# Performance work log

Measured on AMD Instinct MI355X. Metric: run time of the kernel, lower is better.

## Reference

```python
import math
import jax, jax.numpy as jnp
from jax import lax

D_MODEL = 1024
BATCH = 32
SEQ = 256
DEPTH = 2
DEC_BATCH = 8
DEC_SEQ = 1024
PAST_LEN = 256

GRID_W = 64
HEAD_DIM = 64
N_Q_HEADS = 8
N_KV_HEADS = 2
Q_PER_KV = N_Q_HEADS // N_KV_HEADS
ATTN_WIDTH = N_Q_HEADS * HEAD_DIM
KV_WIDTH = N_KV_HEADS * HEAD_DIM
FOURIER_WIDTH = D_MODEL // 4
FOURIER_GROUPS = 4
FOURIER_GROUP_DIM = FOURIER_WIDTH // FOURIER_GROUPS
HYENA_WIDTH = D_MODEL // 4
HYENA_ORDER = 2
HYENA_PROJ = (HYENA_ORDER + 1) * HYENA_WIDTH
SHORT_CONV = 3
HYENA_EMB_DIM = 33
HYENA_BANDS = (HYENA_EMB_DIM - 1) // 2
HYENA_FILTER_WIDTH = 64
HYENA_MIN_DECAY = 3.07
HYENA_MAX_DECAY = 15.35
MIX_WIDTH = FOURIER_WIDTH + HYENA_WIDTH + ATTN_WIDTH
IN_WIDTH = FOURIER_WIDTH + HYENA_PROJ + ATTN_WIDTH + 2 * KV_WIDTH
WINDOW = 128
BLOCK = 128
ROPE_BASE = 10000.0
D_FF = 2816
N_SUB = 3
RMS_EPS = 1e-6


F32 = jnp.float32


def rmsnorm(x, g):
    xf = x.astype(F32)
    y = xf * lax.rsqrt(jnp.mean(xf * xf, axis=-1, keepdims=True) + RMS_EPS)
    return (y * g.astype(F32)).astype(x.dtype)


def modulation(cvec, w, b):
    m = jax.nn.silu(cvec) @ w + b
    return m.reshape(m.shape[0], 1, N_SUB, 3, D_MODEL)


def swiglu(h, wg, wu, wd):
    return (jax.nn.silu(h @ wg) * (h @ wu)) @ wd


def fourier_mix(u):
    b, n, _ = u.shape
    uf = u.astype(F32).reshape(b, n, FOURIER_GROUPS, FOURIER_GROUP_DIM)
    y = jnp.fft.fft2(uf, axes=(1, 3), norm='ortho').real
    return y.reshape(b, n, FOURIER_WIDTH).astype(u.dtype)


def short_conv(x, w):
    n = x.shape[1]
    pad = SHORT_CONV // 2
    xp = jnp.pad(x, ((0, 0), (pad, pad), (0, 0)))
    return sum(xp[:, i:i + n] * w[i] for i in range(SHORT_CONV))


def hyena_filters(n, w1, b1, w2, b2, w3, freq, decay):
    d = jnp.arange(n, dtype=F32)
    t = jnp.linspace(0.0, 1.0, n, dtype=F32)[:, None]
    f = jnp.linspace(1e-4, HYENA_BANDS - 1, HYENA_BANDS, dtype=F32)
    ang = (2.0 * math.pi / n) * d[:, None] * f[None, :]
    feats = jnp.concatenate([t, jnp.cos(ang), -jnp.sin(ang)], axis=-1)
    fr = freq.astype(F32)
    h = jnp.sin(fr * (feats @ w1.astype(F32) + b1.astype(F32)))
    h = jnp.sin(fr * (h @ w2.astype(F32) + b2.astype(F32)))
    h = (h @ w3.astype(F32)).reshape(n, 2, HYENA_ORDER, HYENA_WIDTH)
    window = jnp.exp(-t[:, :, None] * jnp.abs(decay.astype(F32))[None])
    h = h * window[:, None]
    fwd, bwd = h[:, 0], h[:, 1]
    return jnp.concatenate([fwd, jnp.zeros_like(fwd[:1]), bwd[:0:-1]], axis=0)


def fft_long_conv(u, k, bias):
    n = u.shape[1]
    uf = jnp.fft.rfft(u.astype(F32), n=2 * n, axis=1)
    kf = jnp.fft.rfft(k, n=2 * n, axis=0)
    y = jnp.fft.irfft(uf * kf[None], n=2 * n, axis=1)[:, :n] / (2 * n)
    return (y + u.astype(F32) * bias.astype(F32)).astype(u.dtype)


def hyena_mix(u, conv_w, w1, b1, w2, b2, w3, freq, decay, bias):
    z = short_conv(u, conv_w)
    v, g1, g2 = jnp.split(z, HYENA_ORDER + 1, axis=-1)
    k = hyena_filters(u.shape[1], w1, b1, w2, b2, w3, freq, decay)
    z = g1 * fft_long_conv(v, k[:, 0], bias[0])
    return g2 * fft_long_conv(z, k[:, 1], bias[1])


def rope_half(x, ang):
    c = jnp.cos(ang)[None, :, None, :]
    s = jnp.sin(ang)[None, :, None, :]
    x1, x2 = jnp.split(x.astype(F32), 2, axis=-1)
    return jnp.concatenate([x1 * c - x2 * s, x2 * c + x1 * s], axis=-1)


def axial_rope(x):
    n = x.shape[1]
    rows = n // GRID_W
    row = jnp.repeat(jnp.arange(rows, dtype=F32), GRID_W)
    col = jnp.tile(jnp.arange(GRID_W, dtype=F32), rows)
    half = HEAD_DIM // 2
    inv = ROPE_BASE ** (-jnp.arange(0, half, 2, dtype=F32) / half)
    xr, xc = jnp.split(x, 2, axis=-1)
    out = jnp.concatenate([rope_half(xr, row[:, None] * inv[None]),
                           rope_half(xc, col[:, None] * inv[None])], axis=-1)
    return out.astype(x.dtype)


def latent_attention(q, k, v, ck, cv, sink):
    b, n = q.shape[:2]
    nb = n // BLOCK
    c_len = ck.shape[1]
    scale = HEAD_DIM ** -0.5
    qb = q.reshape(b, nb, BLOCK, N_KV_HEADS, Q_PER_KV, HEAD_DIM)
    pad = ((0, 0), (BLOCK, BLOCK), (0, 0), (0, 0))
    kb = jnp.pad(k, pad).reshape(b, nb + 2, BLOCK, N_KV_HEADS, HEAD_DIM)
    vb = jnp.pad(v, pad).reshape(b, nb + 2, BLOCK, N_KV_HEADS, HEAD_DIM)
    band = lambda t: jnp.concatenate([t[:, :-2], t[:, 1:-1], t[:, 2:]], axis=2)
    kband, vband = band(kb), band(vb)
    qi = jnp.arange(BLOCK)
    kj = jnp.arange(3 * BLOCK)
    blk = jnp.arange(nb)
    rel = kj[None, :] - BLOCK - qi[:, None]
    kpos = (blk[:, None] - 1) * BLOCK + kj[None, :]
    valid = (jnp.abs(rel) <= WINDOW)[None] & ((kpos >= 0) & (kpos < n))[:, None, :]
    s_loc = jnp.einsum('bnqhgd,bnshd->bnhgqs', qb, kband, preferred_element_type=F32) * scale
    s_loc = jnp.where(valid[None, :, None, None], s_loc, -jnp.inf)
    s_ctx = jnp.einsum('bnqhgd,bchd->bnhgqc', qb, ck, preferred_element_type=F32) * scale
    s_sink = jnp.broadcast_to(sink.astype(F32).reshape(N_KV_HEADS, Q_PER_KV)[None, None, :, :, None, None],
                              s_loc.shape[:-1] + (1,))
    p = jax.nn.softmax(jnp.concatenate([s_loc, s_ctx, s_sink], axis=-1), axis=-1)
    s_w = 3 * BLOCK
    o = (jnp.einsum('bnhgqs,bnshd->bnqhgd', p[..., :s_w].astype(v.dtype), vband)
         + jnp.einsum('bnhgqc,bchd->bnqhgd', p[..., s_w:s_w + c_len].astype(cv.dtype), cv))
    return o.reshape(b, n, ATTN_WIDTH)


def context_attention(q, k, v, sink):
    b, c_len = q.shape[:2]
    nq = c_len // BLOCK
    scale = HEAD_DIM ** -0.5
    qb = q.reshape(b, nq, BLOCK, N_KV_HEADS, Q_PER_KV, HEAD_DIM).transpose(1, 0, 2, 3, 4, 5)
    sink_col = sink.astype(F32).reshape(N_KV_HEADS, Q_PER_KV)

    def one_block(qblk):
        s = jnp.einsum('bqhgd,bchd->bhgqc', qblk, k, preferred_element_type=F32) * scale
        s_sink = jnp.broadcast_to(sink_col[None, :, :, None, None], s.shape[:-1] + (1,))
        p = jax.nn.softmax(jnp.concatenate([s, s_sink], axis=-1), axis=-1)[..., :c_len]
        return jnp.einsum('bhgqc,bchd->bqhgd', p.astype(v.dtype), v)

    o = lax.map(one_block, qb)
    return o.transpose(1, 0, 2, 3, 4, 5).reshape(b, c_len, ATTN_WIDTH)


def trunk_layer(x, m, latent, ctx_k, ctx_v, g, wg, wu, wd, w_in, w_out, conv_w,
                f_w1, f_b1, f_w2, f_b2, f_w3, f_freq, decay, hbias, sink):
    b, n, _ = x.shape
    h = rmsnorm(x, g[0]) * (1 + m[:, :, 0, 1]) + m[:, :, 0, 0]
    x = x + 0.5 * m[:, :, 0, 2] * rmsnorm(swiglu(h, wg[0], wu[0], wd[0]), g[1])
    h = rmsnorm(x, g[2]) * (1 + m[:, :, 1, 1]) + m[:, :, 1, 0]
    p = h @ w_in
    o1 = FOURIER_WIDTH
    o2 = o1 + HYENA_PROJ
    o3 = o2 + ATTN_WIDTH
    o4 = o3 + KV_WIDTH
    y_f = fourier_mix(p[..., :o1])
    y_h = hyena_mix(p[..., o1:o2], conv_w, f_w1, f_b1, f_w2, f_b2, f_w3, f_freq, decay, hbias)
    q = p[..., o2:o3].reshape(b, n, N_Q_HEADS, HEAD_DIM)
    k = p[..., o3:o4].reshape(b, n, N_KV_HEADS, HEAD_DIM)
    v = p[..., o4:].reshape(b, n, N_KV_HEADS, HEAD_DIM)
    if latent:
        y_a = latent_attention(axial_rope(q), axial_rope(k), v, ctx_k, ctx_v, sink)
    else:
        y_a = context_attention(q, k, v, sink)
    y = jnp.concatenate([y_f, y_h, y_a], axis=-1) @ w_out
    x = x + m[:, :, 1, 2] * rmsnorm(y, g[3])
    h = rmsnorm(x, g[4]) * (1 + m[:, :, 2, 1]) + m[:, :, 2, 0]
    x = x + 0.5 * m[:, :, 2, 2] * rmsnorm(swiglu(h, wg[1], wu[1], wd[1]), g[5])
    return x, k, v


def setup_inputs(seed: int = 0) -> dict:
    key = jax.random.key(seed)
    ks = jax.random.split(key, 24)
    nrm = lambda k, shape, s: jax.random.normal(k, shape, F32) * s
    kv_cache_shape = (DEC_BATCH, DEPTH, PAST_LEN, N_KV_HEADS, HEAD_DIM)
    return {
        'x_prompt': nrm(ks[0], (BATCH, SEQ, D_MODEL), 1.0),
        'x_sample': nrm(ks[1], (DEC_BATCH, DEC_SEQ, D_MODEL), 1.0),
        'cache_k': nrm(ks[2], kv_cache_shape, 1.0),
        'cache_v': nrm(ks[3], kv_cache_shape, 1.0),
        'c': nrm(ks[4], (DEC_BATCH, D_MODEL), 1.0),
        'c_ctx': nrm(ks[5], (D_MODEL,), 1.0),
        'w_mod': nrm(ks[6], (DEPTH, D_MODEL, 3 * N_SUB * D_MODEL), 0.5 * D_MODEL ** -0.5),
        'b_mod': nrm(ks[7], (DEPTH, 3 * N_SUB * D_MODEL), 0.02),
        'norm_g': 1.0 + nrm(ks[8], (DEPTH, 2 * N_SUB, D_MODEL), 0.05),
        'ffn_w_gate': nrm(ks[9], (DEPTH, 2, D_MODEL, D_FF), D_MODEL ** -0.5),
        'ffn_w_up': nrm(ks[10], (DEPTH, 2, D_MODEL, D_FF), D_MODEL ** -0.5),
        'ffn_w_down': nrm(ks[11], (DEPTH, 2, D_FF, D_MODEL), D_FF ** -0.5),
        'w_in': nrm(ks[12], (DEPTH, D_MODEL, IN_WIDTH), D_MODEL ** -0.5),
        'w_out': nrm(ks[13], (DEPTH, MIX_WIDTH, D_MODEL), MIX_WIDTH ** -0.5),
        'hyena_conv_w': nrm(ks[14], (DEPTH, SHORT_CONV, HYENA_PROJ), SHORT_CONV ** -0.5),
        'hyena_f_w1': nrm(ks[15], (DEPTH, HYENA_EMB_DIM, HYENA_FILTER_WIDTH), HYENA_EMB_DIM ** -0.5),
# ... rest of the reference not shown
```

## Files before the change

### kernel.hip

```cpp
#include <hip/hip_runtime.h>
#include <hip/hip_cooperative_groups.h>
#include <cstdio>
namespace cg = cooperative_groups;

#define LAS __attribute__((address_space(3)))
#ifndef DUP_PA
#define DUP_PA 1
#endif
#ifndef DUP_PB
#define DUP_PB 1
#endif
#ifndef DUP_PC
#define DUP_PC 1
#endif
#ifndef DUP_PD
#define DUP_PD 1
#endif
#ifndef DUP_HY
#define DUP_HY 1
#endif
#ifndef DUP_AT
#define DUP_AT 1
#endif
#ifndef DUP_GEMM
// ... 563 lines not shown
template <int MODE>
__device__ void phase_row(const Params& p, int lpost, int spost, int lpre, int spre) {
    const int tid_ = opaque_tid(); const int lane = tid_ & 63, wv = tid_ >> 6;
    const float* mod = (const float*)(p.ws + OFF_MOD);
    const bf16_t* Y = (const bf16_t*)(p.ws + OFF_Y); const float* ssq = (const float*)(p.ws + OFF_SSQ);
    bf16_t* H = (bf16_t*)(p.ws + OFF_H);
    const float factor = (spost == 1) ? 1.0f : 0.5f;
    const int stride = gridDim.x * 8;
    for (int row0 = blockIdx.x * 8 + wv; row0 < NTOK; row0 += 2 * stride) {
        f32x4 x[2][4]; u32x2 yv[2][4]; f32x4 sq[2][4]; int bc[2]; bool ok[2];
#pragma unroll
        for (int q = 0; q < 2; ++q) {
            const int row = row0 + q * stride; ok[q] = row < NTOK; const int rw = ok[q] ? row : row0;
            bc[q] = rw < NCTX ? 0 : 1 + ((rw - NCTX) >> 10);
            if (MODE == 0) { const float* src = rw < NCTX ? p.in[0] + (size_t)rw * D : p.in[1] + (size_t)(rw - NCTX) * D;
#pragma unroll
                for (int j = 0; j < 4; ++j) x[q][j] = *(const f32x4*)(src + j * 256 + lane * 4); }
            else {
#pragma unroll
                for (int j = 0; j < 4; ++j) { x[q][j] = *(const f32x4*)(p.out + (size_t)rw * D + j * 256 + lane * 4); yv[q][j] = *(const u32x2*)(Y + (size_t)rw * D + j * 256 + lane * 4); }
                const f32x4* sp = (const f32x4*)(ssq + (size_t)rw * 16);
#pragma unroll
                for (int j = 0; j < 4; ++j) sq[q][j] = sp[j];
            }
        }
#pragma unroll
        for (int q = 0; q < 2; ++q) {
            const int row = row0 + q * stride;
            if (!ok[q]) continue;
            float* xr = p.out + (size_t)row * D;
            if (MODE != 0) {
                float tot = 0.f;
#pragma unroll
                for (int j = 0; j < 4; ++j) tot += (sq[q][j][0] + sq[q][j][1]) + (sq[q][j][2] + sq[q][j][3]);
                const float rstd = rsqrtf(tot * (1.0f / 1024.0f) + EPS) * factor;
                const float* gate = mod + ((size_t)lpost * 9 + bc[q]) * 9216 + spost * 3072 + 2048;
                const float* gp = p.in[8] + (lpost * 6 + 2 * spost + 1) * 1024;
#pragma unroll
                for (int j = 0; j < 4; ++j) { const int c = j * 256 + lane * 4;
                    const f32x4 gt = *(const f32x4*)(gate + c), gg = *(const f32x4*)(gp + c);
                    x[q][j][0] += gt[0] * gg[0] * rstd * __uint_as_float(yv[q][j].x << 16);
                    x[q][j][1] += gt[1] * gg[1] * rstd * __uint_as_float(yv[q][j].x & 0xFFFF0000u);
                    x[q][j][2] += gt[2] * gg[2] * rstd * __uint_as_float(yv[q][j].y << 16);
                    x[q][j][3] += gt[3] * gg[3] * rstd * __uint_as_float(yv[q][j].y & 0xFFFF0000u); }
            }
#pragma unroll
            for (int j = 0; j < 4; ++j) *(f32x4*)(xr + j * 256 + lane * 4) = x[q][j];
            if (MODE != 2) {
                float s = 0.f;
#pragma unroll
                for (int j = 0; j < 4; ++j) s += x[q][j][0] * x[q][j][0] + x[q][j][1] * x[q][j][1] + x[q][j][2] * x[q][j][2] + x[q][j][3] * x[q][j][3];
#pragma unroll
                for (int o = 32; o >= 1; o >>= 1) s += __shfl_xor(s, o);
                const float rs = rsqrtf(s * (1.0f / 1024.0f) + EPS);
                const float* mb = mod + ((size_t)lpre * 9 + bc[q]) * 9216 + spre * 3072;
                const float* gp = p.in[8] + (lpre * 6 + 2 * spre) * 1024;
#pragma unroll
                for (int j = 0; j < 4; ++j) { const int c = j * 256 + lane * 4;
                    const f32x4 sh = *(const f32x4*)(mb + c), scl = *(const f32x4*)(mb + 1024 + c), gg = *(const f32x4*)(gp + c);
                    f32x4 hh;
#pragma unroll
                    for (int e = 0; e < 4; ++e) hh[e] = x[q][j][e] * rs * gg[e] * (1.0f + scl[e]) + sh[e];
                    u32x2 w; w.x = pk_bf16(hh[0], hh[1]); w.y = pk_bf16(hh[2], hh[3]);
                    *(u32x2*)(H + (size_t)row * D + c) = w; }
            }
        }
    }
}

constexpr int AT_KROWB = 144;
constexpr int AT_VROWB_A = 784, AT_VROWB_B = 528;
constexpr int AT_OFF_V = 320 * AT_KROWB;
struct AttnState { f32x16 O0, O1; float m, lsum; };
template <bool MASK>
__device__ __forceinline__ void attn_tiles(AttnState& st, const bf16x8 (&qf)[4], const LAS unsigned char* Kl, const LAS unsigned char* Vl, int vrowb, int t0, int t1, int dk0, int r, int h) {
    for (int t = t0; t < t1; ++t) {
        const LAS unsigned char* kp = Kl + (t * 32 + r) * AT_KROWB + h * 16;
        bf16x8 kf[4];
#pragma unroll
        for (int kk = 0; kk < 4; ++kk) kf[kk] = *(const LAS bf16x8*)(kp + kk * 32);
        const LAS unsigned char* vp = Vl + r * vrowb + (t * 32 + 4 * h) * 2;
        u32x2 vraw[2][2][2];
#pragma unroll
        for (int dt = 0; dt < 2; ++dt)
#pragma unroll
            for (int s = 0; s < 2; ++s)
#pragma unroll
                for (int q = 0; q < 2; ++q) vraw[dt][s][q] = *(const LAS u32x2*)(vp + dt * 32 * vrowb + (16 * s + 8 * q) * 2);
        f32x16 S;
#pragma unroll
        for (int i = 0; i < 16; ++i) S[i] = 0.f;
#pragma unroll
        for (int kk = 0; kk < 4; ++kk) S = __builtin_amdgcn_mfma_f32_32x32x16_bf16(kf[kk], qf[kk], S, 0, 0, 0);
        if (MASK) {
            const int dk = dk0 + t * 32;
            if (dk <= -128 || dk >= 128) {
#pragma unroll
                for (int i = 0; i < 16; ++i) { const int j = (i & 3) + 8 * (i >> 2) + 4 * h; int dd = dk + j - r; if (dd < 0) dd = -dd; if (dd > 128) S[i] = -1e30f; }
            }
        }
        float mx = S[0];
#pragma unroll
        for (int i = 1; i < 16; ++i) mx = fmaxf(mx, S[i]);
        mx = fmaxf(mx, __shfl_xor(mx, 32));
        const float mn = fmaxf(st.m, mx), corr = __expf(st.m - mn);
        st.m = mn;
        float rs = 0.f;
#pragma unroll
        for (int i = 0; i < 16; ++i) { S[i] = __expf(S[i] - mn); rs += S[i]; }
        rs += __shfl_xor(rs, 32);
        st.lsum = st.lsum * corr + rs;
#pragma unroll
        for (int i = 0; i < 16; ++i) { st.O0[i] *= corr; st.O1[i] *= corr; }
        bf16x8 pf[2];
#pragma unroll
        for (int s = 0; s < 2; ++s) { u32x4 w; w.x = pk_bf16(S[8 * s], S[8 * s + 1]); w.y = pk_bf16(S[8 * s + 2], S[8 * s + 3]); w.z = pk_bf16(S[8 * s + 4], S[8 * s + 5]); w.w = pk_bf16(S[8 * s + 6], S[8 * s + 7]);
            pf[s] = __builtin_bit_cast(bf16x8, w); }
#pragma unroll
        for (int s = 0; s < 2; ++s) {
            u32x4 a0; a0.x = vraw[0][s][0].x; a0.y = vraw[0][s][0].y; a0.z = vraw[0][s][1].x; a0.w = vraw[0][s][1].y;
            u32x4 a1; a1.x = vraw[1][s][0].x; a1.y = vraw[1][s][0].y; a1.z = vraw[1][s][1].x; a1.w = vraw[1][s][1].y;
            st.O0 = __builtin_amdgcn_mfma_f32_32x32x16_bf16(__builtin_bit_cast(bf16x8, a0), pf[s], st.O0, 0, 0, 0);
            st.O1 = __builtin_amdgcn_mfma_f32_32x32x16_bf16(__builtin_bit_cast(bf16x8, a1), pf[s], st.O1, 0, 0, 0);
        }
    }
}
__device__ __forceinline__ void attn_unit(const Params& p, int l, int u, LAS unsigned char* lds, int tid) {
    const int lane = tid & 63, wv = tid >> 6, r = lane & 31, h = lane >> 5;
    const bf16_t* QB = (const bf16_t*)(p.ws + OFF_QB); const bf16_t* KB = (const bf16_t*)(p.ws + OFF_KB); const bf16_t* VT = (const bf16_t*)(p.ws + OFF_VB);
    const bf16_t* CK = (const bf16_t*)(p.ws + OFF_CKB); const bf16_t* CV = (const bf16_t*)(p.ws + OFF_CVT);
    bf16_t* YC = (bf16_t*)(p.ws + OFF_YCAT);
    const int g = wv & 3, qh = wv >> 2;
    const int pass = u < 256; const int v = u & 255;
    int b, kvh, qb, n, rowbase;
    if (!pass) { b = v >> 3; kvh = (v >> 2) & 1; qb = v & 3; n = 256; rowbase = b * 256; }
    else { b = v >> 5; kvh = (v >> 4) & 1; qb = v & 15; n = 1024; rowbase = NCTX + b * 1024; }
    const int head = kvh * 4 + g, q0w = qb * 64 + qh * 32;
    int kloU = 0, khiU = 256;
    if (pass) { kloU = qb * 64 - 128; if (kloU < 0) kloU = 0; khiU = qb * 64 + 192; if (khiU > n) khiU = n; }
    const int nkA = khiU - kloU, npc = nkA * 8, vpr = nkA >> 3;
    const bf16_t* kA = KB + (size_t)(rowbase + kloU) * 128 + kvh * 64;
    const bf16_t* vA = VT + (pass ? VT_LAT + (size_t)b * 128 * 1024 : (size_t)b * 128 * 256) + (size_t)kvh * 64 * n + kloU;
    {
        u32x4 kr[5], vr[5];
#pragma unroll
        for (int it = 0; it < 5; ++it) { const int idx = tid + it * NTHREADS;
            if (idx < npc) { kr[it] = *(const u32x4*)(kA + (size_t)(idx >> 3) * 128 + (idx & 7) * 8);
                const int d = idx / vpr, j = idx - d * vpr; vr[it] = *(const u32x4*)(vA + (size_t)d * n + j * 8); } }
#pragma unroll
        for (int it = 0; it < 5; ++it) { const int idx = tid + it * NTHREADS;
            if (idx < npc) { *(LAS u32x4*)(lds + (idx >> 3) * AT_KROWB + (idx & 7) * 16) = kr[it];
                const int d = idx / vpr, j = idx - d * vpr; *(LAS u32x4*)(lds + AT_OFF_V + d * AT_VROWB_A + j * 16) = vr[it]; } }
    }
    bf16x8 qf[4];
    { const bf16_t* qp = QB + (size_t)(rowbase + q0w + r) * 512 + head * 64 + 8 * h;
#pragma unroll
        for (int kk = 0; kk < 4; ++kk) qf[kk] = *(const bf16x8*)(qp + 16 * kk); }
    AttnState st; st.m = p.in[23][l * 8 + head]; st.lsum = 1.0f;
#pragma unroll
    for (int i = 0; i < 16; ++i) { st.O0[i] = 0.f; st.O1[i] = 0.f; }
    __syncthreads();
    u32x4 kb[4], vb[4];
    if (pass) {
        const bf16_t* kB = CK + ((size_t)(l * 8 + b) * 256) * 128 + kvh * 64;
        const bf16_t* vB = CV + ((size_t)(l * 8 + b) * 128 + kvh * 64) * 256;
#pragma unroll
        for (int it = 0; it < 4; ++it) { const int idx = tid + it * NTHREADS;
            kb[it] = *(const u32x4*)(kB + (size_t)(idx >> 3) * 128 + (idx & 7) * 8);
            vb[it] = *(const u32x4*)(vB + (size_t)(idx >> 5) * 256 + (idx & 31) * 8); }
    }
    {
        int klo = 0, khi = 256;
        if (pass) { klo = q0w - 128; if (klo < 0) klo = 0; khi = q0w + 160; if (khi > n) khi = n; }
        const int t0 = (klo - kloU) >> 5, t1 = (khi - kloU) >> 5;
        if (pass) attn_tiles<true>(st, qf, lds, lds + AT_OFF_V, AT_VROWB_A, t0, t1, kloU - q0w, r, h);
        else attn_tiles<false>(st, qf, lds, lds + AT_OFF_V, AT_VROWB_A, t0, t1, 0, r, h);
    }
    if (pass) {
        __syncthreads();
#pragma unroll
        for (int it = 0; it < 4; ++it) { const int idx = tid + it * NTHREADS;
            *(LAS u32x4*)(lds + (idx >> 3) * AT_KROWB + (idx & 7) * 16) = kb[it];
            *(LAS u32x4*)(lds + AT_OFF_V + (idx >> 5) * AT_VROWB_B + (idx & 31) * 16) = vb[it]; }
        __syncthreads();
        attn_tiles<false>(st, qf, lds, lds + AT_OFF_V, AT_VROWB_B, 0, 8, 0, r, h);
    }
    const float inv = 1.0f / st.lsum;
    bf16_t* op = YC + (size_t)(rowbase + q0w + r) * 1024 + 512 + head * 64 + 4 * h;
#pragma unroll
    for (int gq = 0; gq < 4; ++gq) {
        u32x2 w0; w0.x = pk_bf16(st.O0[4 * gq] * inv, st.O0[4 * gq + 1] * inv); w0.y = pk_bf16(st.O0[4 * gq + 2] * inv, st.O0[4 * gq + 3] * inv);
        u32x2 w1; w1.x = pk_bf16(st.O1[4 * gq] * inv, st.O1[4 * gq + 1] * inv); w1.y = pk_bf16(st.O1[4 * gq + 2] * inv, st.O1[4 * gq + 3] * inv);
        *(u32x2*)(op + 8 * gq) = w0; *(u32x2*)(op + 32 + 8 * gq) = w1;
    }
    __syncthreads();
}
__device__ void attn_mfma(const Params& p, int l, LAS unsigned char* lds) {
    const int tid = opaque_tid();
    for (int u = blockIdx.x; u < 512; u += gridDim.x) attn_unit(p, l, u, lds, tid);
}

template <int NB  , int NBLK  >
__device__ __forceinline__ void hyena_unit(const Params& p, int l, int c, const bf16_t* __restrict__ HTp, int rowbase, const bf16_t* __restrict__ gb, LAS unsigned char* lds, int tid) {
    constexpr int n = 32 * NBLK, NI = 32 / NB, PAD = 32 * (NI - 1);
    constexpr int LENB = (2 * n * 2 - 64 + 255) / 256 * 256 + 64;
    constexpr int UROWB = ((n + 2 * PAD) * 2 + 255) / 256 * 256 + 16;
    constexpr int GSB = (2 * n + 8) * 2;
    constexpr int OFF_F0 = 0, OFF_F1 = 8 * LENB, OFF_U = 16 * LENB, OFF_U2 = OFF_U + NB * UROWB, OFF_G1 = OFF_U2 + NB * UROWB, OFF_G2 = OFF_G1 + NB * n * 2, OFF_GS = OFF_G2 + NB * n * 2;
    static_assert(OFF_GS + 2 * GSB <= 149 * 1024, "hyena LDS");
    const int lane = tid & 63, wv = tid >> 6, r = lane & 31, h = lane >> 5;
    const float* cw = p.in[14] + l * 3 * 768;
    if (tid < 2 * (2 * n / 8)) { const int o = tid / (2 * n / 8), k = tid % (2 * n / 8);
        *(LAS u32x4*)(lds + OFF_GS + o * GSB + k * 16) = *(const u32x4*)(gb + ((size_t)o * 256 + c) * (2 * n) + k * 8); }
    if (tid < 2) *(LAS u32x4*)(lds + OFF_GS + tid * GSB + 2 * n * 2) = (u32x4){0u, 0u, 0u, 0u};
    constexpr int NQ = 3 * NB * (n / 8) / NTHREADS;
#pragma unroll
    for (int it = 0; it < NQ; ++it) {
        const int q = tid + it * NTHREADS;
        const int w = q / (NB * (n / 8)), rem = q % (NB * (n / 8)), b = rem / (n / 8), t0 = (rem % (n / 8)) * 8;
        const int ch = w * 256 + c; const bf16_t* row = HTp + ((size_t)b * 768 + ch) * n;
        const float w0 = cw[ch], w1 = cw[768 + ch], w2 = cw[1536 + ch];
        const u32x4 raw = *(const u32x4*)(row + t0);
        float x[10];
        x[0] = t0 > 0 ? bf2f(row[t0 - 1]) : 0.f; x[9] = t0 + 8 < n ? bf2f(row[t0 + 8]) : 0.f;
        x[1] = __uint_as_float(raw.x << 16); x[2] = __uint_as_float(raw.x & 0xFFFF0000u); x[3] = __uint_as_float(raw.y << 16); x[4] = __uint_as_float(raw.y & 0xFFFF0000u);
        x[5] = __uint_as_float(raw.z << 16); x[6] = __uint_as_float(raw.z & 0xFFFF0000u); x[7] = __uint_as_float(raw.w << 16); x[8] = __uint_as_float(raw.w & 0xFFFF0000u);
        float z[8];
#pragma unroll
        for (int e = 0; e < 8; ++e) z[e] = x[e] * w0 + x[e + 1] * w1 + x[e + 2] * w2;
        u32x4 o; o.x = pk_bf16(z[0], z[1]); o.y = pk_bf16(z[2], z[3]); o.z = pk_bf16(z[4], z[5]); o.w = pk_bf16(z[6], z[7]);
        LAS unsigned char* dst = w == 0 ? lds + OFF_U + b * UROWB + (PAD + t0) * 2 : lds + (w == 1 ? OFF_G1 : OFF_G2) + (b * n + t0) * 2;
        *(LAS u32x4*)dst = o;
    }
    if (PAD > 0) {
        constexpr int FR = PAD / 8, BK_ = (UROWB / 2 - PAD - n) / 8;
        for (int q = tid; q < 2 * NB * (FR + BK_); q += NTHREADS) {
            const int buf = q / (NB * (FR + BK_)), rem = q % (NB * (FR + BK_)), b = rem / (FR + BK_), k = rem % (FR + BK_);
            const int e0 = k < FR ? k * 8 : PAD + n + (k - FR) * 8;
            *(LAS u32x4*)(lds + (buf ? OFF_U2 : OFF_U) + b * UROWB + e0 * 2) = (u32x4){0u, 0u, 0u, 0u};
        }
    }
    __syncthreads();
    if (tid < 2 * (2 * n / 8)) { const int o = tid / (2 * n / 8), k = tid % (2 * n / 8);
        const u32x4 lo = *(const LAS u32x4*)(lds + OFF_GS + o * GSB + k * 16), hi = *(const LAS u32x4*)(lds + OFF_GS + o * GSB + k * 16 + 16);
        const unsigned d[8] = {lo.x, lo.y, lo.z, lo.w, hi.x, hi.y, hi.z, hi.w};
        LAS unsigned char* fdst = lds + (o ? OFF_F1 : OFF_F0) + k * 16;
#pragma unroll
        for (int s = 0; s < 8; ++s) { u32x4 w;
            if ((s & 1) == 0) { w.x = d[s / 2]; w.y = d[s / 2 + 1]; w.z = d[s / 2 + 2]; w.w = d[s / 2 + 3]; }
            else { w.x = __builtin_amdgcn_alignbyte(d[s / 2 + 1], d[s / 2], 2); w.y = __builtin_amdgcn_alignbyte(d[s / 2 + 2], d[s / 2 + 1], 2);
                   w.z = __builtin_amdgcn_alignbyte(d[s / 2 + 3], d[s / 2 + 2], 2); w.w = __builtin_amdgcn_alignbyte(d[s / 2 + 4], d[s / 2 + 3], 2); }
            *(LAS u32x4*)(fdst + s * LENB) = w; }
    }
    __syncthreads();
    const int bcol = NB == 8 ? (r >> 2) : r, ioff = NB == 8 ? (r & 3) : 0, I0 = wv * NI, Icol = I0 + ioff;
    const int si = (7 - r) & 7;
    const int Dlo = I0 + NI - 1 - (NBLK - 1) - (NI - 1), Dhi = I0 + NI - 1;
    bf16_t* YC = (bf16_t*)(p.ws + OFF_YCAT);
#pragma unroll
    for (int o = 0; o < 2; ++o) {
        const LAS unsigned char* ap = lds + (o ? OFF_F1 : OFF_F0) + si * LENB + (n - 1 - r + 8 * h - si) * 2 - 64 * Dlo;
        const LAS unsigned char* bp = lds + (o ? OFF_U2 : OFF_U) + bcol * UROWB + (PAD + 32 * Icol + 8 * h) * 2 - 64 * Dlo;
        f32x16 acc;
#pragma unroll
        for (int i = 0; i < 16; ++i) acc[i] = 0.f;
#pragma unroll 4
        for (int D = Dlo; D <= Dhi; ++D) {
            const bf16x8 a0 = *(const LAS bf16x8*)ap, a1 = *(const LAS bf16x8*)(ap + 32);
            const bf16x8 b0 = *(const LAS bf16x8*)bp, b1 = *(const LAS bf16x8*)(bp + 32);
            acc = __builtin_amdgcn_mfma_f32_32x32x16_bf16(a0, b0, acc, 0, 0, 0);
            acc = __builtin_amdgcn_mfma_f32_32x32x16_bf16(a1, b1, acc, 0, 0, 0);
            ap -= 64; bp -= 64;
        }
        const float bias = p.in[22][(l * 2 + o) * 256 + c];
#pragma unroll
        for (int g = 0; g < 4; ++g) {
            const int t0 = 32 * Icol + 8 * g + 4 * h;
            const u32x2 uin = *(const LAS u32x2*)(lds + (o ? OFF_U2 : OFF_U) + bcol * UROWB + (PAD + t0) * 2);
            const u32x2 gin = *(const LAS u32x2*)(lds + (o ? OFF_G2 : OFF_G1) + (bcol * n + t0) * 2);
            float y[4];
            y[0] = __uint_as_float(gin.x << 16) * (acc[4 * g] + bias * __uint_as_float(uin.x << 16));
            y[1] = __uint_as_float(gin.x & 0xFFFF0000u) * (acc[4 * g + 1] + bias * __uint_as_float(uin.x & 0xFFFF0000u));
            y[2] = __uint_as_float(gin.y << 16) * (acc[4 * g + 2] + bias * __uint_as_float(uin.y << 16));
            y[3] = __uint_as_float(gin.y & 0xFFFF0000u) * (acc[4 * g + 3] + bias * __uint_as_float(uin.y & 0xFFFF0000u));
            if (o == 0) { u32x2 w; w.x = pk_bf16(y[0], y[1]); w.y = pk_bf16(y[2], y[3]);
                *(LAS u32x2*)(lds + OFF_U2 + bcol * UROWB + (PAD + t0) * 2) = w; }
            else { bf16_t* dst = YC + (size_t)(rowbase + bcol * n + t0) * 1024 + 256 + c;
#pragma unroll
                for (int e = 0; e < 4; ++e) dst[(size_t)e * 1024] = f2bf(y[e]); }
        }
        __syncthreads();
    }
}
__device__ void hyena_mfma(const Params& p, int l, LAS unsigned char* lds) {
    const int tid = opaque_tid();
    const bf16_t* HT = (const bf16_t*)(p.ws + OFF_HT);
    const bf16_t* gl = (const bf16_t*)(p.ws + OFF_FILT) + (size_t)l * G_L;
    for (int u = blockIdx.x; u < 512; u += gridDim.x) {
        if (u < 256) hyena_unit<8, 32>(p, l, u, HT + HT_LAT, NCTX, gl + G_CTX, lds, tid);
        else hyena_unit<32, 8>(p, l, u - 256, HT, 0, gl, lds, tid);
    }
}

__global__ void __launch_bounds__(NTHREADS, 2) fwd_megakernel(Params p) {
    extern __shared__ __attribute__((aligned(16))) unsigned char shm[];
    cg::grid_group grid = cg::this_grid();
    LAS unsigned char* lds = (LAS unsigned char*)shm;
    float* ldsf = (float*)shm;
    unsigned char* ws = p.ws;
    const int G = gridDim.x, c = blockIdx.x;

    volatile LAS unsigned* xst = (volatile LAS unsigned*)(lds + 149 * 1024);
    if (threadIdx.x < 4) xst[threadIdx.x] = 0u;
    __syncthreads();
    const XcdBarrier xb = xcd_barrier_post((unsigned*)(ws + OFF_BAR), xst);
    for (int _d = 0; _d < DUP_PREP; ++_d) { phase_prep(p, ldsf); __syncthreads(); }
    if (p.ws == nullptr) grid.sync();
    GSYNC();
    phase_row<0>(p, 0, 0, 0, 0);
    GSYNC();
    for (int l = 0; l < 2; ++l) {
        for (int s = 0; s < 3; ++s) {
            if (s != 1) {
                const int fs = s >> 1;
                { pg8::Gemm g{(const bf16_t*)(ws + OFF_H), (const bf16_t*)(ws + OFF_WGU + (l * 2 + fs) * SZ_WGU), NTOK, 5632, 1024, 1024, 1024};
                    pg8::StaticOrder S; S.init(g.M, g.N, G, c); EpiSwiglu E{(bf16_t*)(ws + OFF_ACT)};
                    for (int _d = 0; _d < DUP_GEMM; ++_d) pg8::gemm_phase(lds, g, S, E); }
                GSYNC();
                { pg8::Gemm g{(const bf16_t*)(ws + OFF_ACT), (const bf16_t*)(ws + OFF_WD + (l * 2 + fs) * SZ_WD), NTOK, 1024, DFF, DFF, DFF};
                    pg8::StaticOrder S; S.init(g.M, g.N, G, c); EpiYssq E{(bf16_t*)(ws + OFF_Y), (float*)(ws + OFF_SSQ)};
                    for (int _d = 0; _d < DUP_GEMM; ++_d) pg8::gemm_phase(lds, g, S, E); }
                GSYNC();
            } else {
                { pg8::Gemm g{(const bf16_t*)(ws + OFF_H), (const bf16_t*)(ws + OFF_WIN + l * SZ_WIN), NTOK, 2048, 1024, 1024, 1024};
                    pg8::StaticOrder S; S.init(g.M, g.N, G, c);
                    EpiWin E{(bf16_t*)(ws + OFF_ZT), (bf16_t*)(ws + OFF_HT), (bf16_t*)(ws + OFF_QB), (bf16_t*)(ws + OFF_KB), (bf16_t*)(ws + OFF_VB), (const float*)(ws + OFF_ROPE),
                             p.out + (size_t)NTOK * D, p.out + (size_t)NTOK * D + (size_t)32 * 2 * 256 * 128, l};
                    for (int _d = 0; _d < DUP_GEMM; ++_d) pg8::gemm_phase(lds, g, S, E); }
                GSYNC();
                { pg8::Gemm g{(const bf16_t*)(ws + OFF_FL), (const bf16_t*)(ws + OFF_ZT) + ZT_LAT, 1024, 2048, 2048, 2048, 2048};
                    pg8::StaticOrder S; S.init(g.M, g.N, G, c); EpiFourier E{(bf16_t*)(ws + OFF_YCAT), NCTX, 1024};
                    for (int _d = 0; _d < DUP_GEMM; ++_d) pg8::gemm_phase(lds, g, S, E); }
                { pg8::Gemm g{(const bf16_t*)(ws + OFF_FC), (const bf16_t*)(ws + OFF_ZT), 256, 8192, 512, 512, 512};
                    pg8::StaticOrder S; S.init(g.M, g.N, G, c - 32); EpiFourier E{(bf16_t*)(ws + OFF_YCAT), 0, 256};
                    for (int _d = 0; _d < DUP_GEMM; ++_d) pg8::gemm_phase(lds, g, S, E); }
                __syncthreads();
                for (int _d = 0; _d < DUP_HY; ++_d) hyena_mfma(p, l, lds);
                for (int _d = 0; _d < DUP_AT; ++_d) attn_mfma(p, l, lds);
                GSYNC();
                { pg8::Gemm g{(const bf16_t*)(ws + OFF_YCAT), (const bf16_t*)(ws + OFF_WOUT + l * SZ_WOUT), NTOK, 1024, 1024, 1024, 1024};
                    pg8::StaticOrder S; S.init(g.M, g.N, G, c); EpiYssq E{(bf16_t*)(ws + OFF_Y), (float*)(ws + OFF_SSQ)};
                    for (int _d = 0; _d < DUP_GEMM; ++_d) pg8::gemm_phase(lds, g, S, E); }
                GSYNC();
            }
            if (l == 1 && s == 2) phase_row<2>(p, l, s, 0, 0);
            else { const int ln = s == 2 ? l + 1 : l, sn = s == 2 ? 0 : s + 1; phase_row<1>(p, l, s, ln, sn); }
            if (!(l == 1 && s == 2)) GSYNC();
        }
    }
}

extern "C" void kernel_launch(void* const* d_in, const int* in_sizes, int n_in, void* d_out, int out_size, void* d_ws, size_t ws_size, hipStream_t stream) {
    constexpr int LDS_BYTES = 149 * 1024 + 256;
    static int grid_blocks = 0;
    if (!grid_blocks) {
        if (n_in != 24 || ws_size < WS_END) { fprintf(stderr, "kernel_launch: bad inputs (n_in %d) or workspace too small (%zu < %zu)\n", n_in, ws_size, (size_t)WS_END); grid_blocks = -1; return; }
        int dev = 0, cus = 0, per_cu = 0;
        hipGetDevice(&dev);
        hipDeviceGetAttribute(&cus, hipDeviceAttributeMultiprocessorCount, dev);
        if (hipFuncSetAttribute((const void*)fwd_megakernel, hipFuncAttributeMaxDynamicSharedMemorySize, LDS_BYTES) != hipSuccess) fprintf(stderr, "kernel_launch: hipFuncSetAttribute failed\n");
        hipOccupancyMaxActiveBlocksPerMultiprocessor(&per_cu, (const void*)fwd_megakernel, NTHREADS, LDS_BYTES);
        if (per_cu < 1) { fprintf(stderr, "kernel_launch: occupancy query says %d blocks per CU\n", per_cu); per_cu = 1; }
        (void)hipGetLastError();
        grid_blocks = cus * per_cu;
        if (grid_blocks > 256) grid_blocks = 256;
    }
    if (grid_blocks < 0) return;
    Params p{};
    for (int i = 0; i < 24; ++i) p.in[i] = (const float*)d_in[i];
    p.out = (float*)d_out; p.ws = (unsigned char*)d_ws;
    (void)hipMemsetAsync((unsigned char*)d_ws + OFF_BAR, 0, 16384, stream);
    void* args[] = {&p};
    hipError_t e = hipLaunchCooperativeKernel((const void*)fwd_megakernel, dim3(grid_blocks), dim3(NTHREADS), args, LDS_BYTES, stream);
    if (e != hipSuccess) fprintf(stderr, "cooperative launch failed: %s (grid %d)\n", hipGetErrorString(e), grid_blocks);
}
```

Before: 1.904 ms.

## Merge Fourier, attention and Hyena mixer work into one dynamic atomic work queue

Replaces the back-to-back statically scheduled mixer stages (two Fourier GEMMs, the Hyena loop, the attention loop) with one list of 1088 heterogeneous units. Blocks take units from a global atomic ticket counter, with the per-block next-unit index broadcast through LDS. The aim is to remove load imbalance and idle tails between mixer sub-phases by letting blocks pull work as they finish, ordered so long latent-side units start first. It adds an atomic and two block barriers per unit. Correctness depends on the counter being zeroed per call and per layer, and on the ticket+256 offset matching the launched grid size.

```diff
diff --git a/kernel.hip b/kernel.hip
--- a/kernel.hip
+++ b/kernel.hip
@@ -889,6 +889,42 @@
     }
 }
 
+
+struct OneUnit { int pm, pn;
+    __device__ __forceinline__ bool next(int i, pg8::Unit& u) const { if (i) return false; u.pm = pm; u.pn = pn; return true; }
+    __device__ __forceinline__ void a_ready(const pg8::Unit&) const {}
+    __device__ __forceinline__ void done(const pg8::Unit&) const {} };
+__device__ void mixer_phase(const Params& p, int l, LAS unsigned char* lds) {
+    constexpr int NU = 32 + 256 + 256 + 32 + 256 + 256;
+    unsigned char* ws = p.ws;
+    unsigned* ctr = (unsigned*)(ws + OFF_BAR) + 64 * l;
+    volatile LAS unsigned* slot = (volatile LAS unsigned*)(lds + 149 * 1024 + 8);
+    const bf16_t* HT = (const bf16_t*)(ws + OFF_HT);
+    const bf16_t* gl = (const bf16_t*)(ws + OFF_FILT) + (size_t)l * G_L;
+    int u = blockIdx.x;
+    while (u < NU) {
+        unsigned ticket = 0;
+        if (threadIdx.x == 0) ticket = __hip_atomic_fetch_add(ctr, 1u, __ATOMIC_RELAXED, __HIP_MEMORY_SCOPE_AGENT);
+        const int tid = opaque_tid();
+        if (u < 32) {
+            pg8::Gemm g{(const bf16_t*)(ws + OFF_FL), (const bf16_t*)(ws + OFF_ZT) + ZT_LAT, 1024, 2048, 2048, 2048, 2048};
+            OneUnit S{u & 3, u >> 2}; EpiFourier E{(bf16_t*)(ws + OFF_YCAT), NCTX, 1024};
+            pg8::gemm_phase(lds, g, S, E);
+        } else if (u < 288) attn_unit(p, l, u - 32, lds, tid);
+        else if (u < 544) hyena_unit<8, 32>(p, l, u - 288, HT + HT_LAT, NCTX, gl + G_CTX, lds, tid);
+        else if (u < 576) {
+            pg8::Gemm g{(const bf16_t*)(ws + OFF_FC), (const bf16_t*)(ws + OFF_ZT), 256, 8192, 512, 512, 512};
+            OneUnit S{0, u - 544}; EpiFourier E{(bf16_t*)(ws + OFF_YCAT), 0, 256};
+            pg8::gemm_phase(lds, g, S, E);
+        } else if (u < 832) attn_unit(p, l, 256 + (u - 576), lds, tid);
+        else hyena_unit<32, 8>(p, l, u - 832, HT, 0, gl, lds, tid);
+        if (threadIdx.x == 0) *slot = ticket + 256u;
+        __syncthreads();
+        u = (int)*slot;
+        __syncthreads();
+    }
+}
+
 __global__ void __launch_bounds__(NTHREADS, 2) fwd_megakernel(Params p) {
     extern __shared__ __attribute__((aligned(16))) unsigned char shm[];
     cg::grid_group grid = cg::this_grid();
@@ -925,15 +961,7 @@
                              p.out + (size_t)NTOK * D, p.out + (size_t)NTOK * D + (size_t)32 * 2 * 256 * 128, l};
                     for (int _d = 0; _d < DUP_GEMM; ++_d) pg8::gemm_phase(lds, g, S, E); }
                 GSYNC();
-                { pg8::Gemm g{(const bf16_t*)(ws + OFF_FL), (const bf16_t*)(ws + OFF_ZT) + ZT_LAT, 1024, 2048, 2048, 2048, 2048};
-                    pg8::StaticOrder S; S.init(g.M, g.N, G, c); EpiFourier E{(bf16_t*)(ws + OFF_YCAT), NCTX, 1024};
-                    for (int _d = 0; _d < DUP_GEMM; ++_d) pg8::gemm_phase(lds, g, S, E); }
-                { pg8::Gemm g{(const bf16_t*)(ws + OFF_FC), (const bf16_t*)(ws + OFF_ZT), 256, 8192, 512, 512, 512};
-                    pg8::StaticOrder S; S.init(g.M, g.N, G, c - 32); EpiFourier E{(bf16_t*)(ws + OFF_YCAT), 0, 256};
-                    for (int _d = 0; _d < DUP_GEMM; ++_d) pg8::gemm_phase(lds, g, S, E); }
-                __syncthreads();
-                for (int _d = 0; _d < DUP_HY; ++_d) hyena_mfma(p, l, lds);
-                for (int _d = 0; _d < DUP_AT; ++_d) attn_mfma(p, l, lds);
+                mixer_phase(p, l, lds);
                 GSYNC();
                 { pg8::Gemm g{(const bf16_t*)(ws + OFF_YCAT), (const bf16_t*)(ws + OFF_WOUT + l * SZ_WOUT), NTOK, 1024, 1024, 1024, 1024};
                     pg8::StaticOrder S; S.init(g.M, g.N, G, c); EpiYssq E{(bf16_t*)(ws + OFF_Y), (float*)(ws + OFF_SSQ)};
```

After: 1.848 ms. 2.9% less time.
